# Optimization experiments

Measured on AMD Instinct MI355X. Metric: run time of the kernel, lower is better.

## Reference

```python
"""Hybrid bidirectional encoder trunk: DEPTH post-norm (DeepNorm) layers.

Each layer:
  x <- LN1(alpha*x + 0.5*SwiGLU_1(x))                  (macaron half-step FFN)
  x <- LN2(alpha*x + W_o [DiffAttn(x) ; SWA_sink(x)])   (parallel head groups)
  x <- LN3(alpha*x + 0.5*SwiGLU_2(x))                  (macaron half-step FFN)
The mixer uses ONE combined input projection whose columns are split into the
differential-attention head group and the windowed GQA (with sink logits) head
group; both groups use rotary positions; outputs are concatenated over head
groups and passed through ONE output projection.

Inputs: x (BATCH, SEQ, D_MODEL) float32, positions (BATCH, SEQ) int32, weights.
Output: (BATCH, SEQ, D_MODEL).
"""
import math
import jax, jax.numpy as jnp
from jax import lax

D_MODEL = 1024
BATCH = 16
SEQ = 4096
DEPTH = 4

HEAD_DIM = 64
MIX_WIDTH = D_MODEL
DIFF_WIDTH = MIX_WIDTH // 2
DIFF_HEADS = DIFF_WIDTH // (2 * HEAD_DIM)
SWA_WIDTH = MIX_WIDTH - DIFF_WIDTH
SWA_Q_HEADS = SWA_WIDTH // HEAD_DIM
SWA_KV_HEADS = 2
SWA_GROUP = SWA_Q_HEADS // SWA_KV_HEADS
WINDOW = 128
BLOCK = 128
D_FF = ((8 * D_MODEL // 3 + 127) // 128) * 128
ROPE_THETA = 10000.0
ALPHA = (2.0 * DEPTH) ** 0.25
BETA = (8.0 * DEPTH) ** -0.25
LN_EPS = 1e-5
RMS_EPS = 1e-5

DQ = DIFF_HEADS * 2 * HEAD_DIM
DK = DIFF_HEADS * 2 * HEAD_DIM
DV = DIFF_HEADS * 2 * HEAD_DIM
SQ = SWA_Q_HEADS * HEAD_DIM
SK = SWA_KV_HEADS * HEAD_DIM
SV = SWA_KV_HEADS * HEAD_DIM
IN_COLS = DQ + DK + DV + SQ + SK + SV


def layer_norm(x, g, b):
    xf = x.astype(jnp.float32)
    mu = jnp.mean(xf, axis=-1, keepdims=True)
    var = jnp.mean(jnp.square(xf - mu), axis=-1, keepdims=True)
    y = (xf - mu) * lax.rsqrt(var + LN_EPS) * g.astype(jnp.float32) + b.astype(jnp.float32)
    return y.astype(x.dtype)


def swiglu(x, w_in, w_out):
    h = x @ w_in
    gate, up = h[..., :D_FF], h[..., D_FF:]
    return (jax.nn.silu(gate) * up) @ w_out


def rope_tables(positions):
    inv = jnp.power(ROPE_THETA, -jnp.arange(0, HEAD_DIM, 2, dtype=jnp.float32) / HEAD_DIM)
    ang = positions.astype(jnp.float32)[..., None] * inv
    ang = jnp.concatenate([ang, ang], axis=-1)[:, :, None, :]
    return jnp.cos(ang), jnp.sin(ang)


def apply_rope(t, cos, sin):
    half = HEAD_DIM // 2
    t1, t2 = t[..., :half], t[..., half:]
    rot = jnp.concatenate([-t2, t1], axis=-1)
    return (t * cos.astype(t.dtype) + rot * sin.astype(t.dtype)).astype(t.dtype)


def diff_attention(q, k, v, lam, subln_g, lambda_init):
    """Bidirectional differential attention, swept over 128-query blocks.
    q, k: (B,S,H,2,Dh) (rotary applied); v: (B,S,H,2Dh); lam: scalar."""
    B, S = q.shape[0], q.shape[1]
    nb = S // BLOCK
    scale = HEAD_DIM ** -0.5
    qb = q.reshape(B, nb, BLOCK, DIFF_HEADS, 2, HEAD_DIM).transpose(1, 0, 2, 3, 4, 5)

    def one_block(q_blk):
        s = jnp.einsum('bqhcd,bkhcd->bhcqk', q_blk, k).astype(jnp.float32) * scale
        p = jax.nn.softmax(s, axis=-1)
        a = p[:, :, 0] - lam * p[:, :, 1]
        return jnp.einsum('bhqk,bkhe->bqhe', a.astype(v.dtype), v)

    o = lax.map(one_block, qb)
    o = o.transpose(1, 0, 2, 3, 4).reshape(B, S, DIFF_HEADS, 2 * HEAD_DIM)
    of = o.astype(jnp.float32)
    of = of * lax.rsqrt(jnp.mean(jnp.square(of), axis=-1, keepdims=True) + RMS_EPS)
    of = of * subln_g.astype(jnp.float32) * (1.0 - lambda_init)
    return of.astype(v.dtype).reshape(B, S, DIFF_WIDTH)


def band_mask(S):
    nb = S // BLOCK
    qpos = jnp.arange(nb)[:, None, None] * BLOCK + jnp.arange(BLOCK)[None, :, None]
    kpos = (jnp.arange(nb)[:, None, None] - 1) * BLOCK + jnp.arange(3 * BLOCK)[None, None, :]
    return (jnp.abs(qpos - kpos) <= WINDOW) & (kpos >= 0) & (kpos < S)


def swa_sink_attention(q, k, v, sink, mask):
    """Centred sliding-window GQA (|i-j| <= WINDOW) with a per-head sink logit,
    computed in banded blocks. q: (B,S,Hq,Dh); k, v: (B,S,Hkv,Dh); sink: (Hq,)."""
    B, S = q.shape[0], q.shape[1]
    nb = S // BLOCK
    scale = HEAD_DIM ** -0.5
    qb = q.reshape(B, nb, BLOCK, SWA_KV_HEADS, SWA_GROUP, HEAD_DIM)

    def band(t):
        tp = jnp.pad(t, ((0, 0), (BLOCK, BLOCK), (0, 0), (0, 0)))
        tp = tp.reshape(B, nb + 2, BLOCK, SWA_KV_HEADS, HEAD_DIM)
        return jnp.concatenate([tp[:, :-2], tp[:, 1:-1], tp[:, 2:]], axis=2)

    kb, vb = band(k), band(v)
    s = jnp.einsum('bnqhgd,bnkhd->bnhgqk', qb, kb).astype(jnp.float32) * scale
    s = jnp.where(mask[None, :, None, None, :, :], s, -jnp.inf)
    sk = sink.astype(jnp.float32).reshape(1, 1, SWA_KV_HEADS, SWA_GROUP, 1, 1)
    m = jnp.maximum(jnp.max(s, axis=-1, keepdims=True), sk)
    e = jnp.exp(s - m)
    p = e / (jnp.sum(e, axis=-1, keepdims=True) + jnp.exp(sk - m))
    o = jnp.einsum('bnhgqk,bnkhd->bnqhgd', p.astype(v.dtype), vb)
    return o.reshape(B, S, SWA_WIDTH)


def hybrid_mixer(x, cos, sin, mask, w_in, w_out, lam_vec, subln_g, sink, lambda_init):
    B, S = x.shape[0], x.shape[1]
    h = x @ w_in
    o0 = 0
    dq = h[..., o0:o0 + DQ]; o0 += DQ
    dk = h[..., o0:o0 + DK]; o0 += DK
    dv = h[..., o0:o0 + DV]; o0 += DV
    sq = h[..., o0:o0 + SQ]; o0 += SQ
    sk = h[..., o0:o0 + SK]; o0 += SK
    sv = h[..., o0:o0 + SV]

    dq = apply_rope(dq.reshape(B, S, 2 * DIFF_HEADS, HEAD_DIM), cos, sin)
    dk = apply_rope(dk.reshape(B, S, 2 * DIFF_HEADS, HEAD_DIM), cos, sin)
    dq = dq.reshape(B, S, DIFF_HEADS, 2, HEAD_DIM)
    dk = dk.reshape(B, S, DIFF_HEADS, 2, HEAD_DIM)
    dv = dv.reshape(B, S, DIFF_HEADS, 2 * HEAD_DIM)
    lv = lam_vec.astype(jnp.float32)
    lam = jnp.exp(jnp.sum(lv[0] * lv[1])) - jnp.exp(jnp.sum(lv[2] * lv[3])) + lambda_init
    y_diff = diff_attention(dq, dk, dv, lam, subln_g, lambda_init)

    sq = apply_rope(sq.reshape(B, S, SWA_Q_HEADS, HEAD_DIM), cos, sin)
    sk = apply_rope(sk.reshape(B, S, SWA_KV_HEADS, HEAD_DIM), cos, sin)
    sv = sv.reshape(B, S, SWA_KV_HEADS, HEAD_DIM)
    y_swa = swa_sink_attention(sq, sk, sv, sink, mask)

    return jnp.concatenate([y_diff, y_swa], axis=-1) @ w_out


def setup_inputs(seed: int = 0) -> dict:
    key = jax.random.key(seed)
    ks = jax.random.split(key, 14)
    f32 = jnp.float32
    x = jax.random.normal(ks[0], (BATCH, SEQ, D_MODEL), f32)
    positions = jnp.broadcast_to(jnp.arange(SEQ, dtype=jnp.int32)[None, :], (BATCH, SEQ))
    col_scale = jnp.concatenate([
        jnp.ones((DQ + DK,), f32), jnp.full((DV,), BETA, f32),
        jnp.ones((SQ + SK,), f32), jnp.full((SV,), BETA, f32)])
    w_in = jax.random.normal(ks[1], (DEPTH, D_MODEL, IN_COLS), f32) * (D_MODEL ** -0.5) * col_scale
    w_out = jax.random.normal(ks[2], (DEPTH, MIX_WIDTH, D_MODEL), f32) * (MIX_WIDTH ** -0.5) * BETA
    diff_lambda = jax.random.normal(ks[3], (DEPTH, 4, HEAD_DIM), f32) * 0.1
    diff_subln_g = 1.0 + 0.02 * jax.random.normal(ks[4], (DEPTH, 2 * HEAD_DIM), f32)
    swa_sink = 0.5 * jax.random.normal(ks[5], (DEPTH, SWA_Q_HEADS), f32)
    ffn1_w_in = jax.random.normal(ks[6], (DEPTH, D_MODEL, 2 * D_FF), f32) * (D_MODEL ** -0.5)
    ffn1_w_out = jax.random.normal(ks[7], (DEPTH, D_FF, D_MODEL), f32) * (D_FF ** -0.5) * BETA
    ffn2_w_in = jax.random.normal(ks[8], (DEPTH, D_MODEL, 2 * D_FF), f32) * (D_MODEL ** -0.5)
    ffn2_w_out = jax.random.normal(ks[9], (DEPTH, D_FF, D_MODEL), f32) * (D_FF ** -0.5) * BETA
    ln_g = 1.0 + 0.02 * jax.random.normal(ks[10], (DEPTH, 3, D_MODEL), f32)
    ln_b = 0.02 * jax.random.normal(ks[11], (DEPTH, 3, D_MODEL), f32)
    return {"x": x, "positions": positions, "w_in": w_in, "w_out": w_out,
            "diff_lambda": diff_lambda, "diff_subln_g": diff_subln_g, "swa_sink": swa_sink,
            "ffn1_w_in": ffn1_w_in, "ffn1_w_out": ffn1_w_out,
            "ffn2_w_in": ffn2_w_in, "ffn2_w_out": ffn2_w_out,
            "ln_g": ln_g, "ln_b": ln_b}


def reference(x, positions, w_in, w_out, diff_lambda, diff_subln_g, swa_sink,
              ffn1_w_in, ffn1_w_out, ffn2_w_in, ffn2_w_out, ln_g, ln_b):
    S = x.shape[1]
    cos, sin = rope_tables(positions)
    mask = band_mask(S)
    for l in range(DEPTH):
        lambda_init = 0.8 - 0.6 * math.exp(-0.3 * l)
        x = layer_norm(ALPHA * x + 0.5 * swiglu(x, ffn1_w_in[l], ffn1_w_out[l]), ln_g[l, 0], ln_b[l, 0])
        mix = hybrid_mixer(x, cos, sin, mask, w_in[l], w_out[l], diff_lambda[l],
                           diff_subln_g[l], swa_sink[l], lambda_init)
        x = layer_norm(ALPHA * x + mix, ln_g[l, 1], ln_b[l, 1])
        x = layer_norm(ALPHA * x + 0.5 * swiglu(x, ffn2_w_in[l], ffn2_w_out[l]), ln_g[l, 2], ln_b[l, 2])
    return x
```

## Files before the change

### kernel.hip

```cpp
#include <hip/hip_runtime.h>
#include <hip/hip_cooperative_groups.h>
#include <cstdio>
#include <cstdint>
#include <cmath>
namespace cg = cooperative_groups;
namespace pg8 {
#define PG8_LAS __attribute__((address_space(3)))
typedef unsigned short bf16_t;
typedef short bf16x8 __attribute__((ext_vector_type(8)));
typedef float f32x4 __attribute__((ext_vector_type(4)));
typedef unsigned u32x4 __attribute__((ext_vector_type(4)));
constexpr int BM = 256, BK = 64, HALF = 128, HTB = HALF * BK * 2  , STAGE_BYTES = 8 * HTB, NXCD = 8, WGM = 8;

__host__ __device__ __forceinline__ int lds_byte(int r, int c) { const int st = (r >> 4) * 2 + (c >> 5), rr = r & 15, cc = c & 31, ob = rr * 64 + cc * 2; return st * 1024 + (ob ^ (((ob >> 9) & 1) << 5)); }
__host__ __device__ __forceinline__ void stage_rc(int b, int& R, int& C) { const int st = b / 1024, sb = b % 1024, swz = sb ^ (((sb >> 9) & 1) << 5); R = (st >> 1) * 16 + swz / 64; C = (st & 1) * 32 + (swz % 64) / 2; }
__host__ __device__ __forceinline__ int perm32(int rho) { const int n = rho >> 4, i = rho & 15; return 8 * (i >> 2) + 4 * n + (i & 3); }

struct Unit { int pm, pn; };
struct Gemm { const bf16_t* A; const bf16_t* Bt; int M, N, K; };

struct StaticOrder {
    int nM, nN, nwg, G, c;
    __host__ __device__ void init(int M, int N, int G_, int c_) { nM = M / BM; nN = N / BM; nwg = nM * nN; G = G_; c = c_; }
    __host__ __device__ bool next(int i, Unit& u) const {
        const long L = (long)i * G + c; if (L >= nwg) return false;
        int wgid = (int)L; { const int q = nwg / NXCD, r = nwg % NXCD, xcd = wgid % NXCD, off = wgid / NXCD; wgid = (xcd < r ? xcd * (q + 1) : r * (q + 1) + (xcd - r) * q) + off; }
        const int nig = WGM * nN, gid = wgid / nig, fm = gid * WGM, gsz = (nM - fm) < WGM ? (nM - fm) : WGM;
        u.pm = fm + ((wgid % nig) % gsz); u.pn = (wgid % nig) / gsz; return true;
    }
    __device__ __forceinline__ void a_ready(const Unit&) const {}
    __device__ __forceinline__ void done(const Unit&) const {}
};

typedef float f32x2_t __attribute__((ext_vector_type(2))); typedef __bf16 bf16x2_t __attribute__((ext_vector_type(2)));
__device__ __forceinline__ unsigned cvtpk(float lo, float hi) { f32x2_t v = {lo, hi}; bf16x2_t b = __builtin_convertvector(v, bf16x2_t); return __builtin_bit_cast(unsigned, b); }
typedef _Float16 f16x8 __attribute__((ext_vector_type(8))); typedef _Float16 f16x2_t __attribute__((ext_vector_type(2)));
template <bool F16> __device__ __forceinline__ f32x4 mma16(bf16x8 a, bf16x8 b, f32x4 c) {
    if constexpr (F16) return __builtin_amdgcn_mfma_f32_16x16x32_f16(__builtin_bit_cast(f16x8, a), __builtin_bit_cast(f16x8, b), c, 0, 0, 0);
    else return __builtin_amdgcn_mfma_f32_16x16x32_bf16(a, b, c, 0, 0, 0);
}
__device__ __forceinline__ unsigned cvtpk_h(float lo, float hi) { f16x2_t v = {(_Float16)lo, (_Float16)hi}; return __builtin_bit_cast(unsigned, v); }
__device__ __forceinline__ float silu_f(float g) { return g * __builtin_amdgcn_rcpf(1.0f + __builtin_amdgcn_exp2f(-1.4426950408889634f * g)); }

typedef float f32x2v __attribute__((ext_vector_type(2)));
struct RowLN {
    const float* st; const float* cs; const float* bw;
    __device__ __forceinline__ void row(int r, float& a, float& c) const {
        if (st) { const f32x2v s = *(const f32x2v*)(st + 2 * (size_t)r); const float mu = s.x * (1.0f / 1024.0f), var = s.y * (1.0f / 1024.0f) - mu * mu; a = rsqrtf(var + 1e-5f); c = -a * mu; }
        else { a = 1.0f; c = 0.0f; }
    }
};
struct EpiSwiGLU {
    static constexpr bool PERM = true, AFTER_DRAIN = false, F16 = true;
    bf16_t* H; int ldh; RowLN ln;
    __device__ __forceinline__ void operator()(const f32x4 (&acc)[2][2][4][2], const Unit& u, int wr, int wc, int fr, int fq) const {
        const int row0 = u.pm * BM + wr * 64 + fr, col0 = u.pn * HALF + wc * 32 + 8 * fq, wrow0 = u.pn * BM + wc * 32 + 8 * fq;
        f32x4 cs[2][2], bw[2][2];
#pragma unroll
        for (int bj = 0; bj < 2; ++bj)
#pragma unroll
            for (int n = 0; n < 2; ++n) { const f32x4 z = (f32x4){0.f, 0.f, 0.f, 0.f}; cs[bj][n] = ln.st ? *(const f32x4*)(ln.cs + wrow0 + bj * HALF + 4 * n) : z; bw[bj][n] = ln.st ? *(const f32x4*)(ln.bw + wrow0 + bj * HALF + 4 * n) : z; }
#pragma unroll
        for (int ai = 0; ai < 2; ++ai)
#pragma unroll
            for (int m = 0; m < 4; ++m) {
                const int row = row0 + ai * HALF + m * 16; float a, c; ln.row(row, a, c);
                const f32x4 g0 = acc[ai][0][m][0] * a + cs[0][0] * c + bw[0][0], g1 = acc[ai][0][m][1] * a + cs[0][1] * c + bw[0][1];
                const f32x4 u0 = acc[ai][1][m][0] * a + cs[1][0] * c + bw[1][0], u1 = acc[ai][1][m][1] * a + cs[1][1] * c + bw[1][1];
                u32x4 w;
                w.x = cvtpk(silu_f(g0[0]) * u0[0], silu_f(g0[1]) * u0[1]); w.y = cvtpk(silu_f(g0[2]) * u0[2], silu_f(g0[3]) * u0[3]);
                w.z = cvtpk(silu_f(g1[0]) * u1[0], silu_f(g1[1]) * u1[1]); w.w = cvtpk(silu_f(g1[2]) * u1[2], silu_f(g1[3]) * u1[3]);
                *(u32x4*)(H + (size_t)row * ldh + col0) = w;
                if (m & 1) asm volatile("" ::: "memory");
            }
    }
};
struct EpiRes {
    static constexpr bool PERM = true, AFTER_DRAIN = false, F16 = false;
    const float* x0; bf16_t* yh; const float* st; const float* g; const float* b; float* st_new; float alpha, s;
    __device__ __forceinline__ void operator()(const f32x4 (&acc)[2][2][4][2], const Unit& u, int wr, int wc, int fr, int fq) const {
        const int row0 = u.pm * BM + wr * 64 + fr, col0 = u.pn * BM + wc * 32 + 8 * fq;
        f32x4 gv[2][2], bv[2][2];
#pragma unroll
        for (int bj = 0; bj < 2; ++bj)
#pragma unroll
            for (int n = 0; n < 2; ++n) { gv[bj][n] = st ? *(const f32x4*)(g + col0 + bj * HALF + 4 * n) : (f32x4){1.f, 1.f, 1.f, 1.f}; bv[bj][n] = st ? *(const f32x4*)(b + col0 + bj * HALF + 4 * n) : (f32x4){0.f, 0.f, 0.f, 0.f}; }
#pragma unroll
        for (int ai = 0; ai < 2; ++ai)
#pragma unroll
            for (int m = 0; m < 4; ++m) {
                const int row = row0 + ai * HALF + m * 16; const size_t off = (size_t)row * 1024 + col0;
                float a = 1.0f, mu = 0.0f;
                if (st) { const f32x2v sv = *(const f32x2v*)(st + 2 * (size_t)row); mu = sv.x * (1.0f / 1024.0f); a = rsqrtf(sv.y * (1.0f / 1024.0f) - mu * mu + 1e-5f); }
                float s1 = 0.f, s2 = 0.f;
#pragma unroll
                for (int bj = 0; bj < 2; ++bj) {
                    f32x4 yp[2];
                    if (st) { const f16x8 hv = *(const f16x8*)(yh + off + bj * HALF);
                        yp[0] = (f32x4){(float)hv[0], (float)hv[1], (float)hv[2], (float)hv[3]}; yp[1] = (f32x4){(float)hv[4], (float)hv[5], (float)hv[6], (float)hv[7]}; }
                    else { yp[0] = *(const f32x4*)(x0 + off + bj * HALF); yp[1] = *(const f32x4*)(x0 + off + bj * HALF + 4); }
                    f32x4 y[2];
#pragma unroll
                    for (int n = 0; n < 2; ++n) { const f32x4 x = (yp[n] - mu) * a * gv[bj][n] + bv[bj][n];
                        y[n] = x * alpha + acc[ai][bj][m][n] * s;
                        s1 += (y[n][0] + y[n][1]) + (y[n][2] + y[n][3]); s2 += (y[n][0] * y[n][0] + y[n][1] * y[n][1]) + (y[n][2] * y[n][2] + y[n][3] * y[n][3]); }
                    u32x4 w; w.x = cvtpk_h(y[0][0], y[0][1]); w.y = cvtpk_h(y[0][2], y[0][3]); w.z = cvtpk_h(y[1][0], y[1][1]); w.w = cvtpk_h(y[1][2], y[1][3]);
                    *(u32x4*)(yh + off + bj * HALF) = w;
                }
                s1 += __shfl_xor(s1, 16); s1 += __shfl_xor(s1, 32); s2 += __shfl_xor(s2, 16); s2 += __shfl_xor(s2, 32);
                if (fq == 0) { atomicAdd(st_new + 2 * (size_t)row, s1); atomicAdd(st_new + 2 * (size_t)row + 1, s2); }
                if (m & 1) asm volatile("" ::: "memory");
            }
    }
};
struct EpiQKV {
    static constexpr bool PERM = true, AFTER_DRAIN = false, F16 = true;
    bf16_t* O; const float* rope; float qscale; RowLN ln;
    __device__ __forceinline__ void operator()(const f32x4 (&acc)[2][2][4][2], const Unit& u, int wr, int wc, int fr, int fq) const {
        const int pn = u.pn, row0 = u.pm * BM + wr * 64 + fr, col0 = pn * BM + wc * 32 + 8 * fq, i0 = 16 * (wc & 1) + 4 * fq;
        const bool anyrope = (pn != 4 && pn != 5);
        const float sc = (pn < 2 || pn == 6 || pn == 7) ? qscale : 1.0f;
        f32x4 cs[2][2], bw[2][2];
#pragma unroll
        for (int bj = 0; bj < 2; ++bj)
#pragma unroll
            for (int n = 0; n < 2; ++n) { cs[bj][n] = *(const f32x4*)(ln.cs + col0 + bj * HALF + 4 * n); bw[bj][n] = *(const f32x4*)(ln.bw + col0 + bj * HALF + 4 * n); }
#pragma unroll
        for (int ai = 0; ai < 2; ++ai)
#pragma unroll
            for (int m = 0; m < 4; ++m) {
                const int row = row0 + ai * HALF + m * 16; float a, c; ln.row(row, a, c);
                f32x4 cs4 = (f32x4){1.f, 1.f, 1.f, 1.f}, sn = (f32x4){0.f, 0.f, 0.f, 0.f};
                if (anyrope) { cs4 = *(const f32x4*)(rope + (size_t)row * 64 + i0); sn = *(const f32x4*)(rope + (size_t)row * 64 + 32 + i0); }
#pragma unroll
                for (int bj = 0; bj < 2; ++bj) {
                    const bool rp = anyrope && !(pn == 8 && bj == 1);
                    f32x4 v0 = acc[ai][bj][m][0] * a + cs[bj][0] * c + bw[bj][0], v1 = acc[ai][bj][m][1] * a + cs[bj][1] * c + bw[bj][1];
                    if (rp) {
                        const f32x4 a0 = v0, a1 = v1;
                        v0[0] = a0[0] * cs4[0] - a0[1] * sn[0]; v0[1] = a0[1] * cs4[0] + a0[0] * sn[0];
                        v0[2] = a0[2] * cs4[1] - a0[3] * sn[1]; v0[3] = a0[3] * cs4[1] + a0[2] * sn[1];
                        v1[0] = a1[0] * cs4[2] - a1[1] * sn[2]; v1[1] = a1[1] * cs4[2] + a1[0] * sn[2];
                        v1[2] = a1[2] * cs4[3] - a1[3] * sn[3]; v1[3] = a1[3] * cs4[3] + a1[2] * sn[3];
                    }
                    v0 = v0 * sc; v1 = v1 * sc;
                    u32x4 w; w.x = cvtpk(v0[0], v0[1]); w.y = cvtpk(v0[2], v0[3]); w.z = cvtpk(v1[0], v1[1]); w.w = cvtpk(v1[2], v1[3]);
                    *(u32x4*)(O + (size_t)row * 2304 + col0 + bj * HALF) = w;
                }
            }
    }
};

template <class Epi, class Sched, bool ALIGN_EPI = false, bool SP2 = false>
__device__ __forceinline__ void gemm_phase(PG8_LAS unsigned char* lds, const Gemm g, const Sched& S, const Epi& E) {
    int tid_ = threadIdx.x; asm volatile("" : "+v"(tid_));
    const int tid = tid_, wid = __builtin_amdgcn_readfirstlane(tid >> 6), lane = tid & 63, wr = wid >> 2, wc = wid & 3, fr = lane & 15, fq = lane >> 4;
    const int K = g.K, nt = K / BK;
    unsigned voffA[2], voffB[2];
#pragma unroll
    for (int i = 0; i < 2; ++i) { int R, C; stage_rc(tid * 16 + i * 8192, R, C); const int Rb = Epi::PERM ? ((R & ~31) + perm32(R & 31)) : R;
        voffA[i] = (unsigned)(R * K + C) * 2u; voffB[i] = (unsigned)(Rb * K + C) * 2u; }
    const size_t kstep = (size_t)(BK * 2);
    const size_t hstep = (size_t)HALF * K * 2;
    const size_t tstep = 2 * hstep;
    const unsigned ldsw = (unsigned)wid * 1024u;
    const int aoff = lds_byte(wr * 64 + fr, fq * 8), boff = lds_byte(wc * 32 + fr, fq * 8);
#define PG8_SA(b, h) (((b) * 2 + (h)) * HTB)
#define PG8_SB(b, h) ((4 + (b) * 2 + (h)) * HTB)
#define PG8_STAGE(bufoff, gbase, voff) do { _Pragma("unroll") for (int _i = 0; _i < 2; ++_i) \
        __builtin_amdgcn_global_load_lds((const unsigned*)((const char*)(gbase) + (voff)[_i]), (PG8_LAS unsigned*)(lds + (bufoff) + ldsw + _i * 8192), 16, 0, 0); } while (0)
#define PG8_LDA(dst, b, h) do { _Pragma("unroll") for (int m = 0; m < 4; ++m) _Pragma("unroll") for (int k = 0; k < 2; ++k) dst[m][k] = *(const PG8_LAS bf16x8*)(lds + PG8_SA(b, h) + aoff + m * 2048 + k * 1024); } while (0)
#define PG8_LDB(dst, b, h) do { _Pragma("unroll") for (int n = 0; n < 2; ++n) _Pragma("unroll") for (int k = 0; k < 2; ++k) dst[n][k] = *(const PG8_LAS bf16x8*)(lds + PG8_SB(b, h) + boff + n * 2048 + k * 1024); } while (0)
#define PG8_MMA(ai, bj, At, Bt) do { __builtin_amdgcn_s_setprio(1); _Pragma("unroll") for (int m = 0; m < 4; ++m) _Pragma("unroll") for (int n = 0; n < 2; ++n) _Pragma("unroll") for (int k = 0; k < 2; ++k) \
        acc[ai][bj][m][n] = mma16<Epi::F16>(Bt[n][k], At[m][k], acc[ai][bj][m][n]); __builtin_amdgcn_s_setprio(0); } while (0)
#define PG8_WAIT_V(n) asm volatile("s_waitcnt vmcnt(" #n ")" ::: "memory")
#define PG8_WAIT_L(n) asm volatile("s_waitcnt lgkmcnt(" #n ")" ::: "memory")
#define PG8_BAR __builtin_amdgcn_s_barrier()
#define PG8_SCHED __builtin_amdgcn_sched_barrier(0)
    Unit cur, nxt; int ui = 0;
    if (!S.next(0, cur)) return;
    f32x4 acc[2][2][4][2];
#pragma unroll
    for (int a = 0; a < 2; ++a)
#pragma unroll
        for (int b = 0; b < 2; ++b)
#pragma unroll
            for (int m = 0; m < 4; ++m)
#pragma unroll
                for (int n = 0; n < 2; ++n) acc[a][b][m][n] = (f32x4){0.f, 0.f, 0.f, 0.f};
    bf16x8 At[4][2], B0[2][2], B1[2][2];
    const char* cA = (const char*)g.A + (size_t)cur.pm * tstep; const char* cB = (const char*)g.Bt + (size_t)cur.pn * tstep;
    S.a_ready(cur);
    if constexpr (SP2) {
        PG8_STAGE(PG8_SB(0, 0), cB, voffB); PG8_STAGE(PG8_SB(0, 1), cB + hstep, voffB); PG8_STAGE(PG8_SA(0, 0), cA, voffA); PG8_STAGE(PG8_SA(0, 1), cA + hstep, voffA);
// ... 212 lines not shown
__device__ __forceinline__ void diff_unit(ALDS unsigned char* ring, const int wid, int lane, const bf16_t* qkv, bf16_t* ymix, const int u, const float lam, const float post, const float* subg) {
    asm volatile("" : "+v"(lane));
    const int bh = u >> 5, qb = u & 31, b = bh >> 2, h = bh & 3, comp = wid >> 2, wq = wid & 3, r32 = lane & 31, hi = lane >> 5;
    const size_t rowbase = (size_t)b * 4096;
    const int q0 = qb * 128 + wq * 32;
    const bf16_t* Qw = qkv + (rowbase + q0) * PITCH + h * 128 + comp * 64;
    const bf16_t* ksrc = qkv + (rowbase + pi23(lane)) * PITCH + 512 + h * 128 + wid * 8;
    const bf16_t* vsrc = qkv + (rowbase + 8 * wid + (lane >> 4)) * PITCH + 1024 + h * 128 + (((lane & 15) ^ ((lane >> 4) << 2)) * 8);
    f32x16 o[4];
    float l = attn_core<128, false>(ring, wid, lane, Qw, ksrc, vsrc, comp * 8192, 0, 64, 0, 0, 0.f, 0.f, o);
    l = halfswap_sum(l);
    const float inv = 1.0f / l;
    ALDS f32x4* X = (ALDS f32x4*)ring + (size_t)wq * (16 * 64);
    if (comp == 1) {
#pragma unroll
        for (int db = 0; db < 4; ++db)
#pragma unroll
            for (int rq = 0; rq < 4; ++rq) X[(db * 4 + rq) * 64 + lane] = (f32x4){o[db][4 * rq] * inv, o[db][4 * rq + 1] * inv, o[db][4 * rq + 2] * inv, o[db][4 * rq + 3] * inv};
    }
    asm volatile("s_waitcnt lgkmcnt(0)\n\ts_barrier" ::: "memory");
    if (comp == 0) {
        float ss = 0.f;
#pragma unroll
        for (int db = 0; db < 4; ++db)
#pragma unroll
            for (int rq = 0; rq < 4; ++rq) { const f32x4 o2 = X[(db * 4 + rq) * 64 + lane];
#pragma unroll
                for (int e = 0; e < 4; ++e) { const float d = o[db][4 * rq + e] * inv - lam * o2[e]; o[db][4 * rq + e] = d; ss += d * d; } }
        ss = halfswap_sum(ss);
        const float rs = rsqrtf(ss * (1.0f / 128.0f) + 1e-5f) * post;
        bf16_t* orow = ymix + (rowbase + q0 + r32) * 1024 + h * 128 + 4 * hi;
#pragma unroll
        for (int db = 0; db < 4; ++db)
#pragma unroll
            for (int rq = 0; rq < 4; ++rq) { const f32x4 gv = *(const f32x4*)(subg + 32 * db + 8 * rq + 4 * hi);
                u32x2 w; w.x = cvtpk(o[db][4 * rq] * rs * gv[0], o[db][4 * rq + 1] * rs * gv[1]); w.y = cvtpk(o[db][4 * rq + 2] * rs * gv[2], o[db][4 * rq + 3] * rs * gv[3]);
                *(u32x2*)(orow + 32 * db + 8 * rq) = w; }
    }
    asm volatile("s_waitcnt lgkmcnt(0)\n\ts_barrier" ::: "memory");
}

__device__ __forceinline__ void swa_unit(ALDS unsigned char* ring, const int wid, int lane, const bf16_t* qkv, bf16_t* ymix, const int u, const float* sink) {
    asm volatile("" : "+v"(lane));
    const int bkv = u >> 6, qblk = u & 63, b = bkv >> 1, kvh = bkv & 1, head = kvh * 4 + (wid >> 1), r32 = lane & 31, hi = lane >> 5;
    const size_t rowbase = (size_t)b * 4096;
    const int q0 = qblk * 64 + (wid & 1) * 32;
    const bf16_t* Qw = qkv + (rowbase + q0) * PITCH + 1536 + head * 64;
    const bf16_t* ksrc = qkv + (rowbase + pi23(lane)) * PITCH + 2048 + kvh * 64 + wid * 8;
    const bf16_t* vsrc = qkv + (rowbase + 8 * wid + (lane >> 3)) * PITCH + 2176 + kvh * 64 + (((lane & 7) ^ (((lane >> 4) & 1) << 2)) * 8);
    const int t0 = (qblk - 2 > 0) ? qblk - 2 : 0, t1 = ((qblk + 2 < 63) ? qblk + 2 : 63) + 1;
    f32x16 o[2];
    float l = attn_core<64, true>(ring, wid, lane, Qw, ksrc, vsrc, 0, t0, t1, qblk, q0 + r32, sink[head] * 1.4426950408889634f, (hi == 0) ? 1.0f : 0.0f, o);
    l = halfswap_sum(l);
    const float inv = 1.0f / l;
    bf16_t* orow = ymix + (rowbase + q0 + r32) * 1024 + 512 + head * 64 + 4 * hi;
#pragma unroll
    for (int db = 0; db < 2; ++db)
#pragma unroll
        for (int rq = 0; rq < 4; ++rq) { u32x2 w; w.x = cvtpk(o[db][4 * rq] * inv, o[db][4 * rq + 1] * inv); w.y = cvtpk(o[db][4 * rq + 2] * inv, o[db][4 * rq + 3] * inv);
            *(u32x2*)(orow + 32 * db + 8 * rq) = w; }
}
}

#ifndef REP_ATT
#define REP_ATT 1
#endif
#ifndef REP_G1
#define REP_G1 1
#endif
#ifndef REP_SYNC
#define REP_SYNC 1
#endif
#ifndef REP_LN
#define REP_LN 1
#endif
#ifndef REP_PRO
#define REP_PRO 1
#endif
constexpr int NWAVES = 8;
constexpr int M = 65536, D = 1024, FF = 2816, NIN = 2304, SEQ = 4096, DEPTH = 4;
constexpr size_t MiB = 1u << 20;
constexpr size_t W1_OFF = 0, W1_B = (size_t)2 * FF * D * 2, W2_OFF = W1_OFF + W1_B, W2_B = (size_t)D * FF * 2, WIN_OFF = W2_OFF + W2_B, WIN_B = (size_t)NIN * D * 2,
                 WO_OFF = WIN_OFF + WIN_B, WO_B = (size_t)D * D * 2, W3_OFF = WO_OFF + WO_B, W4_OFF = W3_OFF + W1_B, WL_STRIDE = W4_OFF + W2_B;
constexpr size_t WS_W = 0, WS_ROPE = 160 * MiB, WS_XB = 176 * MiB, WS_H = 304 * MiB, WS_YM = 656 * MiB, WS_CSBW = 784 * MiB, WS_ST = 785 * MiB, WS_END = 786 * MiB;
constexpr int CSBW_N = 2 * FF;
static_assert((size_t)DEPTH * 3 * 2 * CSBW_N * 4 <= MiB && (size_t)2 * M * 2 * 4 <= MiB, "aux map");
static_assert(WL_STRIDE * DEPTH <= WS_ROPE && WS_ROPE + (size_t)M * 64 * 4 <= WS_XB && WS_XB + (size_t)M * D * 2 <= WS_H && WS_H + (size_t)M * FF * 2 <= WS_YM && WS_YM + (size_t)M * D * 2 <= WS_END, "d_ws map");
constexpr int LDS_BYTES = 147456;
constexpr float ALPHA = 1.681792830507429f;
constexpr float QSCALE = 0.125f * 1.4426950408889634f;

typedef unsigned short bf16;
typedef float f32x4 __attribute__((ext_vector_type(4)));
typedef unsigned v4u __attribute__((ext_vector_type(4)));
typedef unsigned v2u __attribute__((ext_vector_type(2)));
using pg8::cvtpk;

struct Args { const float* in[13]; float* out; unsigned char* ws; float inv[32]; float lam_init[4]; };

__device__ __forceinline__ float wave_sum(float v) {
#pragma unroll
    for (int o = 1; o < 64; o <<= 1) v += __shfl_xor(v, o);
    return v;
}
__device__ __forceinline__ int src_col(int type, int n) {
    if (type == 1) { const int pn = n >> 8, w = n & 255; return (w < 128) ? (128 * pn + w) : (FF + 128 * pn + (w - 128)); }
    if (type == 2) { const bool rp = (n < 1024) || (n >= 1536 && n < 2176); return rp ? ((n & ~63) + ((n & 63) >> 1) + 32 * (n & 1)) : n; }
    return n;
}
template <bool F16> __device__ __forceinline__ void transpose_item(const float* W, int K, int N, int type, const float* gk, bf16* WT, ALDS float* scr, int item, int lane) {
    const int nblk = N / 32, kb = item / nblk, nb = item % nblk, k0 = 64 * kb, n0 = 32 * nb;
    const int sc = src_col(type, n0 + (lane & 31));
#pragma unroll 8
    for (int i = 0; i < 32; ++i) { const int kk = 2 * i + (lane >> 5); scr[kk * 33 + (lane & 31)] = W[(size_t)(k0 + kk) * N + sc] * (gk ? gk[k0 + kk] : 1.0f); }
    asm volatile("s_waitcnt lgkmcnt(0)" ::: "memory");
    const int c = lane & 7;
#pragma unroll
    for (int j = 0; j < 4; ++j) { const int n = (lane >> 3) + 8 * j; const ALDS float* s = scr + (8 * c) * 33 + n;
        v4u o; if (F16) { o.x = pg8::cvtpk_h(s[0 * 33], s[1 * 33]); o.y = pg8::cvtpk_h(s[2 * 33], s[3 * 33]); o.z = pg8::cvtpk_h(s[4 * 33], s[5 * 33]); o.w = pg8::cvtpk_h(s[6 * 33], s[7 * 33]); }
        else { o.x = cvtpk(s[0 * 33], s[1 * 33]); o.y = cvtpk(s[2 * 33], s[3 * 33]); o.z = cvtpk(s[4 * 33], s[5 * 33]); o.w = cvtpk(s[6 * 33], s[7 * 33]); }
        *(v4u*)(WT + (size_t)(n0 + n) * K + k0 + 8 * c) = o; }
    asm volatile("s_waitcnt lgkmcnt(0)" ::: "memory");
}
__device__ __forceinline__ void sincos_f32angle(float ang, float& c, float& s) {
    const double a = (double)ang, k = __builtin_rint(a * 0.63661977236758134308);
    double r = __builtin_fma(-k, 1.57079632679489655800e+00, a); r = __builtin_fma(-k, 6.12323399573676603587e-17, r);
    const double r2 = r * r;
    double sp = -1.0 / 1307674368000.0; sp = sp * r2 + 1.0 / 6227020800.0; sp = sp * r2 - 1.0 / 39916800.0; sp = sp * r2 + 1.0 / 362880.0; sp = sp * r2 - 1.0 / 5040.0; sp = sp * r2 + 1.0 / 120.0; sp = sp * r2 - 1.0 / 6.0;
    const double sn = r + r * r2 * sp;
    double cp = 1.0 / 20922789888000.0; cp = cp * r2 - 1.0 / 87178291200.0; cp = cp * r2 + 1.0 / 479001600.0; cp = cp * r2 - 1.0 / 3628800.0; cp = cp * r2 + 1.0 / 40320.0; cp = cp * r2 - 1.0 / 720.0; cp = cp * r2 + 1.0 / 24.0; cp = cp * r2 - 0.5;
    const double cn = 1.0 + r2 * cp;
    const int q = ((int)k) & 3;
    const double cc = (q == 0) ? cn : (q == 1) ? -sn : (q == 2) ? -cn : sn;
    const double ss = (q == 0) ? sn : (q == 1) ? cn : (q == 2) ? -sn : -cn;
    c = (float)cc; s = (float)ss;
}
__device__ __forceinline__ void ln_row(const float* xrow, const float* g, const float* bta, float* orow, bf16* brow, int lane) {
    asm volatile("" : "+v"(lane));
    const f32x4* xr = (const f32x4*)xrow + lane;
    f32x4 v[4]; float s = 0.f;
#pragma unroll
    for (int j = 0; j < 4; ++j) { v[j] = xr[64 * j]; s += (v[j][0] + v[j][1]) + (v[j][2] + v[j][3]); }
    const float mean = wave_sum(s) * (1.f / D); float s2 = 0.f;
#pragma unroll
    for (int j = 0; j < 4; ++j) { v[j] = v[j] - mean; s2 += (v[j][0] * v[j][0] + v[j][1] * v[j][1]) + (v[j][2] * v[j][2] + v[j][3] * v[j][3]); }
    const float rstd = 1.0f / sqrtf(wave_sum(s2) * (1.f / D) + 1e-5f);
#pragma unroll
    for (int j = 0; j < 4; ++j) { const f32x4 gg = *((const f32x4*)g + lane + 64 * j), bb = *((const f32x4*)bta + lane + 64 * j);
        const f32x4 y = v[j] * rstd * gg + bb;
        *((f32x4*)orow + lane + 64 * j) = y;
        v2u w; w.x = cvtpk(y[0], y[1]); w.y = cvtpk(y[2], y[3]); *((v2u*)brow + lane + 64 * j) = w; }
}

__device__ __forceinline__ void ln_row_h(const bf16* hrow, const float* g, const float* bta, float* orow, int lane) {
    asm volatile("" : "+v"(lane));
    typedef _Float16 h4 __attribute__((ext_vector_type(4)));
    f32x4 v[4]; float s = 0.f;
#pragma unroll
    for (int j = 0; j < 4; ++j) { const h4 h = *((const h4*)hrow + lane + 64 * j); v[j] = (f32x4){(float)h[0], (float)h[1], (float)h[2], (float)h[3]}; s += (v[j][0] + v[j][1]) + (v[j][2] + v[j][3]); }
    const float mean = wave_sum(s) * (1.f / D); float s2 = 0.f;
#pragma unroll
    for (int j = 0; j < 4; ++j) { v[j] = v[j] - mean; s2 += (v[j][0] * v[j][0] + v[j][1] * v[j][1]) + (v[j][2] * v[j][2] + v[j][3] * v[j][3]); }
    const float rstd = 1.0f / sqrtf(wave_sum(s2) * (1.f / D) + 1e-5f);
#pragma unroll
    for (int j = 0; j < 4; ++j) { const f32x4 gg = *((const f32x4*)g + lane + 64 * j), bb = *((const f32x4*)bta + lane + 64 * j);
        *((f32x4*)orow + lane + 64 * j) = v[j] * rstd * gg + bb; }
}

__global__ void __launch_bounds__(NWAVES * 64, 2) fwd_megakernel(Args args) {
    extern __shared__ __attribute__((aligned(16))) unsigned char lds_raw[];
    cg::grid_group grid = cg::this_grid();
#define GSYNC() do { for (int rs_ = 0; rs_ < REP_SYNC; ++rs_) grid.sync(); } while (0)
    ALDS unsigned char* lds = (ALDS unsigned char*)lds_raw;
    const int tid = threadIdx.x, lane = tid & 63, wave = __builtin_amdgcn_readfirstlane(tid >> 6);
    const int G = gridDim.x, bx = blockIdx.x, vcu = (G % 8 == 0) ? (bx % 8) * (G / 8) + bx / 8 : bx;
    unsigned char* ws = args.ws;
    const float* x_in = args.in[0]; const int* positions = (const int*)args.in[1];
    float* out = args.out;
    bf16* XB = (bf16*)(ws + WS_XB); bf16* HB = (bf16*)(ws + WS_H); bf16* QKV = (bf16*)(ws + WS_H); bf16* YM = (bf16*)(ws + WS_YM);
    float* ROPE = (float*)(ws + WS_ROPE); float* CSBW = (float*)(ws + WS_CSBW); float* ST = (float*)(ws + WS_ST);
    const int gw = vcu * NWAVES + wave, NGW = G * NWAVES;

    for (int rep = 0; rep < REP_PRO; ++rep) {
        ALDS float* scr = (ALDS float*)(lds + wave * 16384);
        constexpr int I1 = (D / 64) * (2 * FF / 32), I2 = (FF / 64) * (D / 32), I3 = (D / 64) * (NIN / 32), I4 = (D / 64) * (D / 32), IL = 2 * I1 + 2 * I2 + I3 + I4;
        for (int it = gw; it < IL * DEPTH; it += NGW) {
            const int l = it / IL; int r = it % IL;
            unsigned char* wl = ws + WS_W + (size_t)l * WL_STRIDE;
            if (r < I1) { transpose_item<true>(args.in[7] + (size_t)l * D * 2 * FF, D, 2 * FF, 1, (l > 0) ? args.in[11] + (size_t)((l - 1) * 3 + 2) * D : nullptr, (bf16*)(wl + W1_OFF), scr, r, lane); continue; } r -= I1;
            if (r < I2) { transpose_item<false>(args.in[8] + (size_t)l * FF * D, FF, D, 0, nullptr, (bf16*)(wl + W2_OFF), scr, r, lane); continue; } r -= I2;
            if (r < I3) { transpose_item<true>(args.in[2] + (size_t)l * D * NIN, D, NIN, 2, args.in[11] + (size_t)(l * 3) * D, (bf16*)(wl + WIN_OFF), scr, r, lane); continue; } r -= I3;
            if (r < I4) { transpose_item<false>(args.in[3] + (size_t)l * D * D, D, D, 0, nullptr, (bf16*)(wl + WO_OFF), scr, r, lane); continue; } r -= I4;
            if (r < I1) { transpose_item<true>(args.in[9] + (size_t)l * D * 2 * FF, D, 2 * FF, 1, args.in[11] + (size_t)(l * 3 + 1) * D, (bf16*)(wl + W3_OFF), scr, r, lane); continue; } r -= I1;
            transpose_item<false>(args.in[10] + (size_t)l * FF * D, FF, D, 0, nullptr, (bf16*)(wl + W4_OFF), scr, r, lane);
        }
        const size_t gt = (size_t)vcu * (NWAVES * 64) + tid, GT = (size_t)G * NWAVES * 64;
        for (size_t i = gt; i < (size_t)M * D / 4; i += GT) { const f32x4 v = *((const f32x4*)x_in + i); v2u w; w.x = pg8::cvtpk_h(v[0], v[1]); w.y = pg8::cvtpk_h(v[2], v[3]); *((v2u*)XB + i) = w; }
        for (size_t i = gt; i < (size_t)M * 32; i += GT) { const int row = (int)(i >> 5), k = (int)(i & 31); float c, s; sincos_f32angle((float)positions[row] * args.inv[k], c, s);
            ROPE[(size_t)row * 64 + k] = c; ROPE[(size_t)row * 64 + 32 + k] = s; }
        for (size_t i = gt; i < (size_t)M * 2; i += GT) ST[i] = 0.f;
        {
            ALDS float* red = (ALDS float*)(lds + 131072);
            constexpr int CG0 = 2 * FF / 64, CG1 = NIN / 64, CGL = 2 * CG0 + CG1;
            for (int cgi = vcu; cgi < CGL * DEPTH; cgi += G) {
                const int l = cgi / CGL; int r = cgi % CGL; int j = 0;
                if (r >= CG0) { r -= CG0; j = 1; if (r >= CG1) { r -= CG1; j = 2; } }
                const int lnidx = (j == 0) ? (l - 1) * 3 + 2 : (j == 1) ? l * 3 : l * 3 + 1;
                if (lnidx < 0) continue;
                const int N = (j == 1) ? NIN : 2 * FF, type = (j == 1) ? 2 : 1;
                const float* W = (j == 0) ? args.in[7] + (size_t)l * D * 2 * FF : (j == 1) ? args.in[2] + (size_t)l * D * NIN : args.in[9] + (size_t)l * D * 2 * FF;
                const float* gk = args.in[11] + (size_t)lnidx * D; const float* bk = args.in[12] + (size_t)lnidx * D;
                const int n = r * 64 + lane, sc = src_col(type, n);
                float c1 = 0.f, b1 = 0.f;
#pragma unroll 16
                for (int k = wave * 128; k < wave * 128 + 128; ++k) { const float w = W[(size_t)k * N + sc]; const float gw = gk[k] * w;
                    c1 += (float)(_Float16)gw; b1 += bk[k] * w; }
                red[(wave * 64 + lane) * 2] = c1; red[(wave * 64 + lane) * 2 + 1] = b1;
                __syncthreads();
                if (wave == 0) { float cc = 0.f, bb = 0.f;
#pragma unroll
                    for (int w8 = 0; w8 < 8; ++w8) { cc += red[(w8 * 64 + lane) * 2]; bb += red[(w8 * 64 + lane) * 2 + 1]; }
                    float* dst = CSBW + (size_t)((l * 3 + j) * 2) * CSBW_N; dst[n] = cc; dst[CSBW_N + n] = bb; }
                __syncthreads();
            }
        }
    }
    GSYNC();

#define ZERO_ST(buf_) do { int t_ = tid; asm volatile("" : "+v"(t_)); float* z_ = ST + (size_t)(buf_) * M * 2; for (int i_ = vcu * (NWAVES * 64) + t_; i_ < M * 2; i_ += G * NWAVES * 64) { z_[i_] = 0.f; asm volatile("" : "+v"(i_)); } } while (0)
    for (int l = 0; l < DEPTH; ++l) {
        unsigned char* wl = ws + WS_W + (size_t)l * WL_STRIDE;
        const float* lng = args.in[11]; const float* lnb = args.in[12];
        { const int k = 3 * l; ZERO_ST(k & 1);
          const float* cb = CSBW + (size_t)((l * 3 + 0) * 2) * CSBW_N;
          pg8::Gemm g{XB, (const bf16*)(wl + W1_OFF), M, 2 * FF, D}; pg8::StaticOrder S; S.init(M, 2 * FF, G, bx);
          pg8::EpiSwiGLU E{HB, FF, pg8::RowLN{(k == 0) ? nullptr : ST + (size_t)((k - 1) & 1) * M * 2, cb, cb + CSBW_N}};
          for (int rep = 0; rep < REP_G1; ++rep) pg8::gemm_phase<pg8::EpiSwiGLU, pg8::StaticOrder, true, true>(lds, g, S, E); }
        GSYNC();
        { const int k = 3 * l;
          pg8::Gemm g{HB, (const bf16*)(wl + W2_OFF), M, D, FF}; pg8::StaticOrder S; S.init(M, D, G, bx);
          pg8::EpiRes E{x_in, XB, (k == 0) ? nullptr : ST + (size_t)((k - 1) & 1) * M * 2, lng + (size_t)(k > 0 ? k - 1 : 0) * D, lnb + (size_t)(k > 0 ? k - 1 : 0) * D, ST + (size_t)(k & 1) * M * 2, ALPHA, 0.5f};
          pg8::gemm_phase<pg8::EpiRes, pg8::StaticOrder, true, true>(lds, g, S, E); }
        GSYNC();
        { const int k = 3 * l + 1; ZERO_ST(k & 1);
          const float* cb = CSBW + (size_t)((l * 3 + 1) * 2) * CSBW_N;
          pg8::Gemm g{XB, (const bf16*)(wl + WIN_OFF), M, NIN, D}; pg8::StaticOrder S; S.init(M, NIN, G, bx);
          pg8::EpiQKV E{QKV, ROPE, QSCALE, pg8::RowLN{ST + (size_t)((k - 1) & 1) * M * 2, cb, cb + CSBW_N}};
          pg8::gemm_phase<pg8::EpiQKV, pg8::StaticOrder, true, true>(lds, g, S, E); }
        GSYNC();
        {
            const float* lv = args.in[4] + (size_t)l * 256;
            int la = lane; asm volatile("" : "+v"(la));
            const float a1 = wave_sum(lv[la] * lv[64 + la]), a2 = wave_sum(lv[128 + la] * lv[192 + la]);
            const float lam_init = args.lam_init[l], lam = expf(a1) - expf(a2) + lam_init;
            const float* subg = args.in[5] + (size_t)l * 128; const float* sink = args.in[6] + (size_t)l * 8;
            for (int rep = 0; rep < REP_ATT; ++rep) {
            for (int u = vcu; u < 2048; u += G) att::diff_unit(lds, wave, lane, QKV, YM, u, lam, 1.0f - lam_init, subg);
            for (int u = vcu; u < 2048; u += G) att::swa_unit(lds, wave, lane, QKV, YM, u, sink);
            }
        }
        GSYNC();
        { const int k = 3 * l + 1;
          pg8::Gemm g{YM, (const bf16*)(wl + WO_OFF), M, D, D}; pg8::StaticOrder S; S.init(M, D, G, bx);
          pg8::EpiRes E{x_in, XB, ST + (size_t)((k - 1) & 1) * M * 2, lng + (size_t)(k - 1) * D, lnb + (size_t)(k - 1) * D, ST + (size_t)(k & 1) * M * 2, ALPHA, 1.0f};
          pg8::gemm_phase<pg8::EpiRes, pg8::StaticOrder, true, true>(lds, g, S, E); }
        GSYNC();
        { const int k = 3 * l + 2; ZERO_ST(k & 1);
          const float* cb = CSBW + (size_t)((l * 3 + 2) * 2) * CSBW_N;
          pg8::Gemm g{XB, (const bf16*)(wl + W3_OFF), M, 2 * FF, D}; pg8::StaticOrder S; S.init(M, 2 * FF, G, bx);
          pg8::EpiSwiGLU E{HB, FF, pg8::RowLN{ST + (size_t)((k - 1) & 1) * M * 2, cb, cb + CSBW_N}};
          for (int rep = 0; rep < REP_G1; ++rep) pg8::gemm_phase<pg8::EpiSwiGLU, pg8::StaticOrder, true, true>(lds, g, S, E); }
        GSYNC();
        { const int k = 3 * l + 2;
          pg8::Gemm g{HB, (const bf16*)(wl + W4_OFF), M, D, FF}; pg8::StaticOrder S; S.init(M, D, G, bx);
          pg8::EpiRes E{x_in, XB, ST + (size_t)((k - 1) & 1) * M * 2, lng + (size_t)(k - 1) * D, lnb + (size_t)(k - 1) * D, ST + (size_t)(k & 1) * M * 2, ALPHA, 0.5f};
          pg8::gemm_phase<pg8::EpiRes, pg8::StaticOrder, true, true>(lds, g, S, E); }
        GSYNC();
    }
    for (int m = gw; m < M; m += NGW) ln_row_h(XB + (size_t)m * D, args.in[11] + (size_t)11 * D, args.in[12] + (size_t)11 * D, out + (size_t)m * D, lane);
}

extern "C" void kernel_launch(void* const* d_in, const int* in_sizes, int n_in, void* d_out, int out_size, void* d_ws, size_t ws_size, hipStream_t stream) {
    static int grid = 0;
    if (grid == 0) {
        if (n_in != 13 || in_sizes[0] != M * D || out_size != M * D || ws_size < WS_END) { fprintf(stderr, "kernel_launch: unexpected shapes (n_in %d, in0 %d, out %d, ws %zu); nothing launched\n", n_in, n_in > 0 ? in_sizes[0] : -1, out_size, ws_size); grid = -1; return; }
        int dev = 0, cus = 0, per_cu = 0;
        if (hipGetDevice(&dev) != hipSuccess || hipDeviceGetAttribute(&cus, hipDeviceAttributeMultiprocessorCount, dev) != hipSuccess) { grid = -1; return; }
        if (hipFuncSetAttribute((const void*)fwd_megakernel, hipFuncAttributeMaxDynamicSharedMemorySize, LDS_BYTES) != hipSuccess) { fprintf(stderr, "kernel_launch: hipFuncSetAttribute failed\n"); grid = -1; return; }
        if (hipOccupancyMaxActiveBlocksPerMultiprocessor(&per_cu, (const void*)fwd_megakernel, NWAVES * 64, LDS_BYTES) != hipSuccess || per_cu < 1) { fprintf(stderr, "kernel_launch: occupancy query gives %d\n", per_cu); per_cu = 1; }
        (void)hipGetLastError();
        grid = cus * 1;
    }
    if (grid < 0) return;
    Args a{};
    for (int i = 0; i < 13; ++i) a.in[i] = (const float*)d_in[i];
    a.out = (float*)d_out; a.ws = (unsigned char*)d_ws;
    for (int i = 0; i < 32; ++i) a.inv[i] = (float)pow(10000.0, -(double)(2 * i) / 64.0);
    for (int l = 0; l < 4; ++l) a.lam_init[l] = (float)(0.8 - 0.6 * exp(-0.3 * (double)l));
    void* kargs[] = {&a};
    const hipError_t e = hipLaunchCooperativeKernel((const void*)fwd_megakernel, dim3(grid), dim3(NWAVES * 64), kargs, LDS_BYTES, stream);
    if (e != hipSuccess) fprintf(stderr, "kernel_launch: cooperative launch failed: %s (grid %d)\n", hipGetErrorString(e), grid);
}
```

Baseline: 15.99 ms.

## Replace cooperative grid.sync with hierarchical per-XCD atomic barrier

Swaps the cooperative-groups grid barrier inside the layer loop for a two-level barrier. Blocks first synchronize within their XCD through atomic counters, then one leader per XCD synchronizes across XCDs. The barrier words are zeroed with a memset before each launch, and the barrier has a spin timeout fallback. It also loosens some compiler memory fences in the epilogues. The aim is to cut the cost of the many grid-wide syncs, at the risk of subtle ordering bugs and an extra memset launch.

```diff
diff --git a/kernel.hip b/kernel.hip
--- a/kernel.hip
+++ b/kernel.hip
@@ -71,7 +71,6 @@
                 w.x = cvtpk(silu_f(g0[0]) * u0[0], silu_f(g0[1]) * u0[1]); w.y = cvtpk(silu_f(g0[2]) * u0[2], silu_f(g0[3]) * u0[3]);
                 w.z = cvtpk(silu_f(g1[0]) * u1[0], silu_f(g1[1]) * u1[1]); w.w = cvtpk(silu_f(g1[2]) * u1[2], silu_f(g1[3]) * u1[3]);
                 *(u32x4*)(H + (size_t)row * ldh + col0) = w;
-                if (m & 1) asm volatile("" ::: "memory");
             }
     }
 };
@@ -109,7 +108,7 @@
                 }
                 s1 += __shfl_xor(s1, 16); s1 += __shfl_xor(s1, 32); s2 += __shfl_xor(s2, 16); s2 += __shfl_xor(s2, 32);
                 if (fq == 0) { atomicAdd(st_new + 2 * (size_t)row, s1); atomicAdd(st_new + 2 * (size_t)row + 1, s2); }
-                if (m & 1) asm volatile("" ::: "memory");
+                if (m == 3) asm volatile("" ::: "memory");
             }
     }
 };
@@ -488,7 +487,8 @@
 constexpr size_t MiB = 1u << 20;
 constexpr size_t W1_OFF = 0, W1_B = (size_t)2 * FF * D * 2, W2_OFF = W1_OFF + W1_B, W2_B = (size_t)D * FF * 2, WIN_OFF = W2_OFF + W2_B, WIN_B = (size_t)NIN * D * 2,
                  WO_OFF = WIN_OFF + WIN_B, WO_B = (size_t)D * D * 2, W3_OFF = WO_OFF + WO_B, W4_OFF = W3_OFF + W1_B, WL_STRIDE = W4_OFF + W2_B;
-constexpr size_t WS_W = 0, WS_ROPE = 160 * MiB, WS_XB = 176 * MiB, WS_H = 304 * MiB, WS_YM = 656 * MiB, WS_CSBW = 784 * MiB, WS_ST = 785 * MiB, WS_END = 786 * MiB;
+constexpr size_t WS_W = 0, WS_ROPE = 160 * MiB, WS_XB = 176 * MiB, WS_H = 304 * MiB, WS_YM = 656 * MiB, WS_CSBW = 784 * MiB, WS_ST = 785 * MiB, WS_CTL = 786 * MiB, WS_END = 787 * MiB;
+constexpr size_t CTL_ZERO_BYTES = 16384;
 constexpr int CSBW_N = 2 * FF;
 static_assert((size_t)DEPTH * 3 * 2 * CSBW_N * 4 <= MiB && (size_t)2 * M * 2 * 4 <= MiB, "aux map");
 static_assert(WL_STRIDE * DEPTH <= WS_ROPE && WS_ROPE + (size_t)M * 64 * 4 <= WS_XB && WS_XB + (size_t)M * D * 2 <= WS_H && WS_H + (size_t)M * FF * 2 <= WS_YM && WS_YM + (size_t)M * D * 2 <= WS_END, "d_ws map");
@@ -558,6 +558,74 @@
         v2u w; w.x = cvtpk(y[0], y[1]); w.y = cvtpk(y[2], y[3]); *((v2u*)brow + lane + 64 * j) = w; }
 }
 
+#define XB_TMO      128
+#define XB_XCNT(j)  (256  + 64 * (j))
+#define XB_XSUB(j)  (1280 + 64 * (j))
+#define XB_XGEN(j)  (2304 + 64 * (j))
+#define XB_TOP      3328
+#define XB_TOPGEN   3392
+#define XCD_BAR_WORDS 3456
+#define XB_SPIN_CAP (1u << 18)
+
+__device__ __forceinline__ unsigned xb_ld(unsigned* p)              { return __hip_atomic_load(p, __ATOMIC_RELAXED, __HIP_MEMORY_SCOPE_AGENT); }
+__device__ __forceinline__ unsigned xb_add(unsigned* p, unsigned v) { return __hip_atomic_fetch_add(p, v, __ATOMIC_RELAXED, __HIP_MEMORY_SCOPE_AGENT); }
+__device__ __forceinline__ unsigned xb_xcc_id() { return (unsigned)__builtin_amdgcn_s_getreg((3 << 11) | 20) & 0xFu; }
+#define XB_SPIN(cond, bar) do { unsigned _sp = 0; while (cond) { __builtin_amdgcn_s_sleep(1); \
+    if ((++_sp & 255u) == 0u) { if (xb_ld(&(bar)[XB_TMO])) break; if (_sp > XB_SPIN_CAP) { atomicAdd(&(bar)[XB_TMO], 1u); break; } } } } while (0)
+
+struct XcdBarrier {
+    unsigned* bar; unsigned x;
+    volatile ALDS unsigned* st;
+};
+
+__device__ __forceinline__ XcdBarrier xcd_barrier_post(unsigned* bar, volatile ALDS unsigned* st) {
+    XcdBarrier b; b.bar = bar; b.x = xb_xcc_id(); b.st = st;
+    if (threadIdx.x == 0) (void)xb_add(&bar[XB_XCNT(b.x)], 1u);
+    return b;
+}
+__device__ __forceinline__ void xcd_barrier_complete(unsigned* bar, unsigned x, unsigned& nloc, unsigned& nx) {
+    const unsigned G = gridDim.x * gridDim.y * gridDim.z;
+    unsigned sum, cnt, mine, sp = 0u;
+    for (;;) {
+        sum = 0u; cnt = 0u; mine = 0u;
+#pragma unroll
+        for (unsigned j = 0; j < 16; ++j) { const unsigned c = xb_ld(&bar[XB_XCNT(j)]); sum += c; cnt += (c > 0u) ? 1u : 0u; mine = (j == x) ? c : mine; }
+        if (sum == G) break;
+        __builtin_amdgcn_s_sleep(1);
+        if ((++sp & 255u) == 0u) { if (xb_ld(&bar[XB_TMO])) break; if (sp > XB_SPIN_CAP) { atomicAdd(&bar[XB_TMO], 1u); break; } }
+    }
+    nloc = mine > 0u ? mine : 1u; nx = cnt > 0u ? cnt : 1u;
+}
+
+__device__ __forceinline__ void xcd_barrier(const XcdBarrier& b) {
+    asm volatile("s_waitcnt vmcnt(0)" ::: "memory");
+    __syncthreads();
+    if (threadIdx.x == 0) {
+        unsigned* bar = b.bar;
+        __builtin_amdgcn_s_waitcnt(0);
+        unsigned nloc = b.st[0], nx = b.st[1];
+        if (nloc == 0u) { xcd_barrier_complete(bar, b.x, nloc, nx); b.st[0] = nloc; b.st[1] = nx; }
+        const unsigned old = xb_add(&bar[XB_XSUB(b.x)], 1u);
+        const unsigned gen = old / nloc;
+        if (old + 1u == (gen + 1u) * nloc) {
+            __builtin_amdgcn_fence(__ATOMIC_RELEASE, "agent");
+            asm volatile("s_waitcnt vmcnt(0)" ::: "memory");
+            const unsigned og = xb_add(&bar[XB_TOP], 1u);
+            const unsigned tg = og / nx;
+            if (og + 1u == (tg + 1u) * nx) xb_add(&bar[XB_TOPGEN], 1u);
+            else XB_SPIN(xb_ld(&bar[XB_TOPGEN]) == tg, bar);
+            __builtin_amdgcn_fence(__ATOMIC_ACQUIRE, "agent");
+            xb_add(&bar[XB_XGEN(b.x)], 1u);
+            asm volatile("s_waitcnt vmcnt(0)" ::: "memory");
+        } else {
+            XB_SPIN(xb_ld(&bar[XB_XGEN(b.x)]) == gen, bar);
+            __builtin_amdgcn_fence(__ATOMIC_ACQUIRE, "agent");
+            asm volatile("s_waitcnt vmcnt(0)" ::: "memory");
+        }
+    }
+    __syncthreads();
+}
+
 __device__ __forceinline__ void ln_row_h(const bf16* hrow, const float* g, const float* bta, float* orow, int lane) {
     asm volatile("" : "+v"(lane));
     typedef _Float16 h4 __attribute__((ext_vector_type(4)));
@@ -576,7 +644,7 @@
 __global__ void __launch_bounds__(NWAVES * 64, 2) fwd_megakernel(Args args) {
     extern __shared__ __attribute__((aligned(16))) unsigned char lds_raw[];
     cg::grid_group grid = cg::this_grid();
-#define GSYNC() do { for (int rs_ = 0; rs_ < REP_SYNC; ++rs_) grid.sync(); } while (0)
+#define GSYNC() xcd_barrier(bar)
     ALDS unsigned char* lds = (ALDS unsigned char*)lds_raw;
     const int tid = threadIdx.x, lane = tid & 63, wave = __builtin_amdgcn_readfirstlane(tid >> 6);
     const int G = gridDim.x, bx = blockIdx.x, vcu = (G % 8 == 0) ? (bx % 8) * (G / 8) + bx / 8 : bx;
@@ -586,6 +654,10 @@
     bf16* XB = (bf16*)(ws + WS_XB); bf16* HB = (bf16*)(ws + WS_H); bf16* QKV = (bf16*)(ws + WS_H); bf16* YM = (bf16*)(ws + WS_YM);
     float* ROPE = (float*)(ws + WS_ROPE); float* CSBW = (float*)(ws + WS_CSBW); float* ST = (float*)(ws + WS_ST);
     const int gw = vcu * NWAVES + wave, NGW = G * NWAVES;
+    volatile ALDS unsigned* bst = (volatile ALDS unsigned*)(lds + 131072 + 8192);
+    if (tid < 2) bst[tid] = 0u;
+    __syncthreads();
+    XcdBarrier bar = xcd_barrier_post((unsigned*)(ws + WS_CTL), bst);
 
     for (int rep = 0; rep < REP_PRO; ++rep) {
         ALDS float* scr = (ALDS float*)(lds + wave * 16384);
@@ -631,7 +703,7 @@
             }
         }
     }
-    GSYNC();
+    grid.sync();
 
 #define ZERO_ST(buf_) do { int t_ = tid; asm volatile("" : "+v"(t_)); float* z_ = ST + (size_t)(buf_) * M * 2; for (int i_ = vcu * (NWAVES * 64) + t_; i_ < M * 2; i_ += G * NWAVES * 64) { z_[i_] = 0.f; asm volatile("" : "+v"(i_)); } } while (0)
     for (int l = 0; l < DEPTH; ++l) {
@@ -698,6 +770,7 @@
         grid = cus * 1;
     }
     if (grid < 0) return;
+    if (hipMemsetAsync((char*)d_ws + WS_CTL, 0, CTL_ZERO_BYTES, stream) != hipSuccess) { fprintf(stderr, "kernel_launch: memset of the barrier words failed\n"); return; }
     Args a{};
     for (int i = 0; i < 13; ++i) a.in[i] = (const float*)d_in[i];
     a.out = (float*)d_out; a.ws = (unsigned char*)d_ws;
```

Result: no change. 15.72 ms (-1.7%).
